# Kernel tuning notes

Hardware: AMD Instinct MI355X
Metric: run time of the kernel (lower is better)

The kernel has to match this reference:

```python
"""Hybrid diffusion / flow-matching backbone: 2 interleaved layers over latent tokens with a context prefix.

Layer i uses token mixer (i mod 2): 0 = differential attention (Diff-Transformer) with 2-D axial rotary
positions on the latent grid; 1 = FNet-style Fourier mixing over 8 channel groups. Every layer is followed
by a dense SwiGLU FFN. Every sub-layer uses sandwich RMSNorm (pre and post) with adaLN shift/scale/gate from
SiLU(c) (latent tokens) or SiLU(c_ctx) (context tokens) through the layer's linear map.
Context tokens share the trunk weights, read only context tokens, carry no position; latent queries attend
in one softmax to all latent keys plus all context keys.

Inputs:  x (BATCH, SEQ, D_MODEL), c (BATCH, D_MODEL), ctx (BATCH, CTX_LEN, D_MODEL), c_ctx (D_MODEL,), weights.
Output:  latent stream (BATCH, SEQ, D_MODEL).
"""
import math
import jax, jax.numpy as jnp
from jax import lax

D_MODEL = 2048
BATCH = 4
SEQ = 4096
DEPTH = 2

GRID_W = 64
CTX_LEN = 256
N_MIXERS = 2
N_ATTN_LAYERS = (DEPTH + N_MIXERS - 1) // N_MIXERS
N_FOURIER_LAYERS = DEPTH // N_MIXERS
HEAD_DIM = 64
VALUE_DIM = 2 * HEAD_DIM
N_HEADS = D_MODEL // VALUE_DIM
Q_WIDTH = N_HEADS * 2 * HEAD_DIM
ATTN_WIDTH = N_HEADS * VALUE_DIM
ATTN_SCALE = HEAD_DIM ** -0.5
Q_BLOCK = 128
ROPE_THETA = 10000.0
ROPE_FREQS = HEAD_DIM // 4
FOURIER_GROUPS = 8
FOURIER_WIDTH = D_MODEL
FOURIER_GROUP_DIM = FOURIER_WIDTH // FOURIER_GROUPS
FFN_HIDDEN = ((8 * D_MODEL // 3 + 255) // 256) * 256
RMS_EPS = 1e-6


def rms_norm(x, g):
    xf = x.astype(jnp.float32)
    y = xf * lax.rsqrt(jnp.mean(xf * xf, axis=-1, keepdims=True) + RMS_EPS)
    return (y * g.astype(jnp.float32)).astype(x.dtype)


def ada_params(cond, w_mod, b_mod):
    m = jax.nn.silu(cond) @ w_mod + b_mod
    return jnp.split(m[..., None, :], 6, axis=-1)


def modulate(h, shift, scale):
    return h * (1.0 + scale) + shift


def axial_rope_tables(n_tokens):
    rows_count = n_tokens // GRID_W
    row = jnp.repeat(jnp.arange(rows_count), GRID_W)
    col = jnp.tile(jnp.arange(GRID_W), rows_count)
    inv_freq = ROPE_THETA ** (-jnp.arange(ROPE_FREQS, dtype=jnp.float32) / ROPE_FREQS)
    ang = jnp.stack([row[:, None] * inv_freq, col[:, None] * inv_freq], axis=1)
    return jnp.cos(ang), jnp.sin(ang)


def apply_axial_rope(x, cos, sin):
    xs = x.reshape(x.shape[:-1] + (2, 2, ROPE_FREQS))
    xa, xb = xs[..., 0, :], xs[..., 1, :]
    c = cos[None, :, None, None].astype(x.dtype)
    s = sin[None, :, None, None].astype(x.dtype)
    out = jnp.stack([xa * c - xb * s, xb * c + xa * s], axis=-2)
    return out.reshape(x.shape)


def diff_attention(h_lat, h_ctx, w_qkv, w_o, lam, subln_g, lambda_init, cos, sin, with_ctx_queries):
    B, N, _ = h_lat.shape
    Lc = h_ctx.shape[1]
    lf = lam.astype(jnp.float32)
    lam_full = jnp.exp(jnp.sum(lf[0] * lf[1])) - jnp.exp(jnp.sum(lf[2] * lf[3])) + lambda_init

    q_l, k_l, v_l = jnp.split(h_lat @ w_qkv, [Q_WIDTH, 2 * Q_WIDTH], axis=-1)
    q_l = apply_axial_rope(q_l.reshape(B, N, N_HEADS, 2, HEAD_DIM), cos, sin)
    k_l = apply_axial_rope(k_l.reshape(B, N, N_HEADS, 2, HEAD_DIM), cos, sin)
    v_l = v_l.reshape(B, N, N_HEADS, VALUE_DIM)
    k_c, v_c = jnp.split(h_ctx @ w_qkv[:, Q_WIDTH:], 2, axis=-1)
    k_c = k_c.reshape(B, Lc, N_HEADS, 2, HEAD_DIM)
    v_c = v_c.reshape(B, Lc, N_HEADS, VALUE_DIM)
    k_all = jnp.concatenate([k_l, k_c], axis=1)
    v_all = jnp.concatenate([v_l, v_c], axis=1)

    def attend(q, k, v):
        s = jnp.einsum('bqhcd,bkhcd->bhcqk', q, k).astype(jnp.float32) * ATTN_SCALE
        p = jax.nn.softmax(s, axis=-1)
        a = (p[:, :, 0] - lam_full * p[:, :, 1]).astype(v.dtype)
        o = jnp.einsum('bhqk,bkhe->bqhe', a, v)
        o = rms_norm(o, subln_g) * (1.0 - lambda_init)
        return o.reshape(o.shape[0], o.shape[1], ATTN_WIDTH)

    n_blocks = N // Q_BLOCK
    q_blocks = q_l.reshape(B, n_blocks, Q_BLOCK, N_HEADS, 2, HEAD_DIM).swapaxes(0, 1)
    o_l = lax.map(lambda qb: attend(qb, k_all, v_all), q_blocks)
    y_l = o_l.swapaxes(0, 1).reshape(B, N, ATTN_WIDTH) @ w_o
    y_c = None
    if with_ctx_queries:
        q_c = (h_ctx @ w_qkv[:, :Q_WIDTH]).reshape(B, Lc, N_HEADS, 2, HEAD_DIM)
        y_c = attend(q_c, k_c, v_c) @ w_o
    return y_l, y_c


def fourier_mix(h, w_in, w_out):
    B, N, _ = h.shape
    u = (h @ w_in).reshape(B, N, FOURIER_GROUPS, FOURIER_GROUP_DIM).astype(jnp.float32)
    f = jnp.fft.fft2(u, axes=(1, 3), norm='ortho').real
    return f.astype(h.dtype).reshape(B, N, FOURIER_WIDTH) @ w_out


def swiglu(h, w_gu, w_down):
    g, u = jnp.split(h @ w_gu, 2, axis=-1)
    return (jax.nn.silu(g) * u) @ w_down


def setup_inputs(seed: int = 0) -> dict:
    key = jax.random.key(seed)
    ks = jax.random.split(key, 16)
    nrm = jax.random.normal
    D = D_MODEL
    return {
        'x': nrm(ks[0], (BATCH, SEQ, D), jnp.float32),
        'c': nrm(ks[1], (BATCH, D), jnp.float32),
        'ctx': nrm(ks[2], (BATCH, CTX_LEN, D), jnp.float32),
        'c_ctx': nrm(ks[3], (D,), jnp.float32),
        'mod_w': nrm(ks[4], (DEPTH, D, 6 * D), jnp.float32) * (0.5 * D ** -0.5),
        'mod_b': 0.01 * nrm(ks[5], (DEPTH, 6 * D), jnp.float32),
        'norm_g': 1.0 + 0.05 * nrm(ks[6], (DEPTH, 4, D), jnp.float32),
        'ffn_w_gu': nrm(ks[7], (DEPTH, D, 2 * FFN_HIDDEN), jnp.float32) * D ** -0.5,
        'ffn_w_down': nrm(ks[8], (DEPTH, FFN_HIDDEN, D), jnp.float32) * FFN_HIDDEN ** -0.5,
        'attn_w_qkv': nrm(ks[9], (N_ATTN_LAYERS, D, 2 * Q_WIDTH + ATTN_WIDTH), jnp.float32) * D ** -0.5,
        'attn_w_o': nrm(ks[10], (N_ATTN_LAYERS, ATTN_WIDTH, D), jnp.float32) * ATTN_WIDTH ** -0.5,
        'attn_lambda': 0.1 * nrm(ks[11], (N_ATTN_LAYERS, 4, HEAD_DIM), jnp.float32),
        'attn_subln_g': 1.0 + 0.05 * nrm(ks[12], (N_ATTN_LAYERS, VALUE_DIM), jnp.float32),
        'four_w_in': nrm(ks[13], (N_FOURIER_LAYERS, D, FOURIER_WIDTH), jnp.float32) * D ** -0.5,
        'four_w_out': nrm(ks[14], (N_FOURIER_LAYERS, FOURIER_WIDTH, D), jnp.float32) * FOURIER_WIDTH ** -0.5,
    }


def reference(x, c, ctx, c_ctx, mod_w, mod_b, norm_g, ffn_w_gu, ffn_w_down, attn_w_qkv, attn_w_o,
              attn_lambda, attn_subln_g, four_w_in, four_w_out):
    n_tokens = x.shape[1]
    cos, sin = axial_rope_tables(n_tokens)
    x_c = ctx
    last_ctx_reader = max(i for i in range(DEPTH) if i % N_MIXERS == 0)
    for i in range(DEPTH):
        j = i // N_MIXERS
        is_attn = (i % N_MIXERS) == 0
        ctx_update = i < last_ctx_reader
        need_h_c = ctx_update or (is_attn and i <= last_ctx_reader)
        g = norm_g[i]
        sh1, sc1, gt1, sh2, sc2, gt2 = ada_params(c, mod_w[i], mod_b[i])
        h_l = modulate(rms_norm(x, g[0]), sh1, sc1)
        if need_h_c:
            csh1, csc1, cgt1, csh2, csc2, cgt2 = ada_params(c_ctx, mod_w[i], mod_b[i])
            h_c = modulate(rms_norm(x_c, g[0]), csh1, csc1)
        if is_attn:
            lambda_init = 0.8 - 0.6 * math.exp(-0.3 * i)
            y_l, y_c = diff_attention(h_l, h_c, attn_w_qkv[j], attn_w_o[j], attn_lambda[j], attn_subln_g[j],
                                      lambda_init, cos, sin, ctx_update)
        else:
            y_l = fourier_mix(h_l, four_w_in[j], four_w_out[j])
            y_c = fourier_mix(h_c, four_w_in[j], four_w_out[j]) if ctx_update else None
        x = x + gt1 * rms_norm(y_l, g[1])
        x = x + gt2 * rms_norm(swiglu(modulate(rms_norm(x, g[2]), sh2, sc2), ffn_w_gu[i], ffn_w_down[i]), g[3])
        if ctx_update:
            x_c = x_c + cgt1 * rms_norm(y_c, g[1])
            x_c = x_c + cgt2 * rms_norm(swiglu(modulate(rms_norm(x_c, g[2]), csh2, csc2), ffn_w_gu[i], ffn_w_down[i]), g[3])
    return x
```

## Files before the change

kernel.hip:

```cpp
#include <hip/hip_runtime.h>
#include <hip/hip_cooperative_groups.h>
#include <cstdio>
#include <cstdint>
namespace cg = cooperative_groups;

#define LAS __attribute__((address_space(3)))
typedef unsigned short bf16_t;
typedef short bf16x8 __attribute__((ext_vector_type(8)));
typedef short s16x4 __attribute__((ext_vector_type(4)));
typedef float f32x4 __attribute__((ext_vector_type(4)));
typedef float f32x2 __attribute__((ext_vector_type(2)));
typedef float f32x16 __attribute__((ext_vector_type(16)));
typedef unsigned u32x4 __attribute__((ext_vector_type(4)));
typedef unsigned u32x2 __attribute__((ext_vector_type(2)));

constexpr int D = 2048, NB = 4, SEQ = 4096, M = NB * SEQ, LC = 256, MC = NB * LC, MT = M + MC;
constexpr int NH = 16, HD = 64, VD = 128, NQKV = 6144, FF = 5632, NGU = 2 * FF, SK = SEQ + LC;
constexpr float RMS_EPS = 1e-6f;
constexpr float QSCALE = 0.125f * 1.4426950408889634f;

constexpr size_t MiB = 1u << 20;
constexpr size_t WS_ADA = 1 * MiB;
constexpr size_t WS_ROPE = 1 * MiB + 768 * 1024;
constexpr size_t WS_D1 = 2 * MiB;
// ... 7 lines not shown
constexpr size_t WS_WGU = 51 * MiB;
constexpr size_t WS_WDN = 139 * MiB;
constexpr size_t WS_HB = 183 * MiB;
constexpr size_t WS_YB = 251 * MiB;
constexpr size_t WS_R = 315 * MiB;
constexpr size_t WS_Q = WS_R;
constexpr size_t WS_K = WS_R + 64 * MiB;
constexpr size_t WS_V = WS_R + 132 * MiB;
constexpr size_t WS_O = WS_R + 200 * MiB;
constexpr size_t WS_HID = WS_R;
constexpr size_t WS_U = WS_R + 200 * MiB;
constexpr size_t WS_A2 = WS_R;
constexpr size_t WS_X = WS_R + 128 * MiB;
constexpr size_t WS_F = WS_R;
constexpr size_t WS_XR = WS_R + 264 * MiB;
constexpr size_t WS_END = WS_R + 328 * MiB;

constexpr int LDS_BYTES = 147456;

typedef __bf16 bf16x2_t __attribute__((ext_vector_type(2)));
__device__ __forceinline__ unsigned cvt_pk_bf16(float lo, float hi) { const f32x2 v = {lo, hi}; const bf16x2_t b = __builtin_convertvector(v, bf16x2_t); return __builtin_bit_cast(unsigned, b); }
__device__ __forceinline__ float bf2f(unsigned short b) { return __uint_as_float(((unsigned)b) << 16); }
__device__ __forceinline__ float bflo(unsigned w) { return __uint_as_float(w << 16); }
__device__ __forceinline__ float bfhi(unsigned w) { return __uint_as_float(w & 0xffff0000u); }
__device__ __forceinline__ float wave_sum(float v) {
#pragma unroll
    for (int o = 1; o < 64; o <<= 1) v += __shfl_xor(v, o);
    return v;
}
__device__ __forceinline__ float silu_f(float v) { return v / (1.f + __expf(-v)); }

// ... 133 lines not shown
        const int L = i * G + c; if (L >= nU) return false;
        size_t z = 0; asm volatile("" : "+s"(z));
        u.pm = 0; u.pn = L; u.aoff = z; u.boff = (size_t)L * BM * ldb * 2; u.coff = 0; return true;
    }
};
struct SchedChan {
    int G, c;
    __device__ __forceinline__ bool next(int i, Unit& u) const {
        const int L = i * G + c; if (L >= 512) return false;
        u.pm = L >> 3; u.pn = L & 7;
        size_t z = 0; asm volatile("" : "+s"(z));
        u.aoff = ((size_t)u.pm * BM * 4096 + u.pn * 512) * 2; u.boff = z; u.coff = (size_t)u.pm * BM * D + u.pn * BM; return true;
    }
};

struct EpiPlain {
    bf16_t* O; int ldc;
    __device__ __forceinline__ void operator()(const f32x4 (&acc)[2][2][4][2], const Unit& u, int wr, int wc, int fr, int fq) const {
        bf16_t* base = O + u.coff + (size_t)(wr * 64 + fr) * ldc + wc * 32 + 8 * fq;
#pragma unroll
        for (int ai = 0; ai < 2; ++ai)
#pragma unroll
            for (int m = 0; m < 4; ++m) { bf16_t* rowp = base + (size_t)(ai * HALF + m * 16) * ldc;
#pragma unroll
                for (int bj = 0; bj < 2; ++bj) { const f32x4 v0 = acc[ai][bj][m][0], v1 = acc[ai][bj][m][1];
                    u32x4 w; w.x = cvt_pk_bf16(v0[0], v0[1]); w.y = cvt_pk_bf16(v0[2], v0[3]); w.z = cvt_pk_bf16(v1[0], v1[1]); w.w = cvt_pk_bf16(v1[2], v1[3]);
                    *(u32x4*)(rowp + bj * HALF) = w; } }
    }
};
struct EpiSwiGLU {
// ... 35 lines not shown
    }
};
struct EpiFft2 {
    bf16_t* X;
    __device__ __forceinline__ void operator()(const f32x4 (&acc)[2][2][4][2], const Unit& u, int wr, int wc, int fr, int fq) const {
        const int bk = u.pn >> 3, b = bk >> 5, k1p = bk & 31, gq = u.pn & 7;
#pragma unroll
        for (int ai = 0; ai < 2; ++ai)
#pragma unroll
            for (int m = 0; m < 4; ++m) { const int k2 = 16 * m + fr, tok = b * SEQ + 2 * k1p + ai + 64 * k2;
                bf16_t* rowp = X + (size_t)tok * 4096 + gq * 512 + wr * 256 + wc * 32 + 8 * fq;
#pragma unroll
                for (int bj = 0; bj < 2; ++bj) { const f32x4 v0 = acc[ai][bj][m][0], v1 = acc[ai][bj][m][1];
                    u32x4 w; w.x = cvt_pk_bf16(v0[0], v0[1]); w.y = cvt_pk_bf16(v0[2], v0[3]); w.z = cvt_pk_bf16(v1[0], v1[1]); w.w = cvt_pk_bf16(v1[2], v1[3]);
                    *(u32x4*)(rowp + bj * HALF) = w; } }
    }
};
struct EpiQKV {
    bf16_t *Q, *K, *V; const float* rope;
    __device__ __forceinline__ void operator()(const f32x4 (&acc)[2][2][4][2], const Unit& u, int wr, int wc, int fr, int fq) const {
        const int sec = u.pn >> 3, h0 = (u.pn & 7) * 2;
        const bool latent = u.pm < 64;
        const int b = latent ? (u.pm >> 4) : (u.pm - 64);
        const int tok0 = (latent ? (u.pm & 15) * 256 : SEQ) + wr * 64 + fr;
        const int cm = wc >> 1, axis = wc & 1;
#pragma unroll
        for (int ai = 0; ai < 2; ++ai)
#pragma unroll
            for (int m = 0; m < 4; ++m) {
                const int tok = tok0 + ai * HALF + m * 16;
// ... 16 lines not shown
    }
};
}

namespace att {
constexpr int NT = SK / 64;
constexpr int PD = 3, NS = PD + 1;
constexpr int KSL = 16384, VSL = 16384;
constexpr int KR = 0, VR = NS * KSL;
constexpr int XCH = 0, OST = 65536, SUBG = 132 * 1024, LAMO = SUBG + 512;
static_assert(VR + NS * VSL <= SUBG, "attention rings overlap the constants");
constexpr float THR = 8.f;
__device__ __forceinline__ float xmax(float v) { auto rr = __builtin_amdgcn_permlane32_swap(__float_as_uint(v), __float_as_uint(v), false, false); return fmaxf(__uint_as_float(rr[0]), __uint_as_float(rr[1])); }
__device__ __forceinline__ float xsum(float v) { auto rr = __builtin_amdgcn_permlane32_swap(__float_as_uint(v), __float_as_uint(v), false, false); return __uint_as_float(rr[0]) + __uint_as_float(rr[1]); }
#define MX3(a, b, c) __builtin_fmaxf(__builtin_fmaxf((a), (b)), (c))

__device__ __forceinline__ void attn_unit(int b, int h, int qb, const bf16_t* Q, const bf16_t* K, const bf16_t* V, bf16_t* O, LAS unsigned char* lds) {
    int tid = threadIdx.x; asm volatile("" : "+v"(tid));
    const int lane = tid & 63, r32 = lane & 31, hi = lane >> 5; const int wid = __builtin_amdgcn_readfirstlane(tid >> 6);
    const int cm = wid >> 2, wq = wid & 3;
    const bf16_t* Qp = Q + ((size_t)(((b * NH + h) * 2 + cm) * SEQ + qb * 128 + wq * 32 + r32)) * HD + hi * 8;
    const int kkey = tid >> 3;
    const bf16_t* K0g = K + ((size_t)((b * NH + h) * 2) * SK) * HD + (size_t)kkey * HD + (((tid & 7) ^ ((kkey >> 1) & 7)) * 8);
    const bf16_t* K1g = K0g + (size_t)SK * HD;
    const bf16_t* Vg0 = V + (size_t)((b * NH + h) * SK) * VD + (size_t)((((tid >> 6) & 3) * 16) + ((tid >> 2) & 15)) * VD + (tid >> 8) * 32 + (tid & 3) * 8;
    const bf16_t* Vg1 = Vg0 + 64;
    const unsigned wbase = (unsigned)wid * 1024u;
    const unsigned lds_base = (unsigned)(size_t)lds;
    const int toff = (qb * 17) % NT;
#define GLDS16(gsrc, ldsoff) do { unsigned keep_; const unsigned dst_ = (unsigned)__builtin_amdgcn_readfirstlane((int)(lds_base + (ldsoff))); \
// ... 16 lines not shown
    int kro4[4];
#pragma unroll
    for (int d0 = 0; d0 < 4; ++d0) kro4[d0] = cm * 8192 + r32 * 128 + (((2 * d0 + hi) ^ ((r32 >> 1) & 7)) * 16);
    const int vro = VR + ((lane >> 4) & 1) * 32 + (lane & 3) * 8 + (4 * hi + ((lane & 15) >> 2)) * 64;
#define ATT_QK(P0, P1, so) do { P0 = (f32x16){}; P1 = (f32x16){}; _Pragma("unroll") for (int d0 = 0; d0 < 4; ++d0) { \
        const bf16x8 k0_ = *(const LAS bf16x8*)(lds + (so) + kro4[d0]); const bf16x8 k1_ = *(const LAS bf16x8*)(lds + (so) + kro4[d0] + 4096); \
        P0 = __builtin_amdgcn_mfma_f32_32x32x16_bf16(k0_, qr[d0], P0, 0, 0, 0); P1 = __builtin_amdgcn_mfma_f32_32x32x16_bf16(k1_, qr[d0], P1, 0, 0, 0); } } while (0)
    f32x16 pA0, pA1, pB0, pB1;
    ATT_WAITBAR(10);
    ATT_QK(pA0, pA1, KR);
    { float a_ = -1e30f;
#pragma unroll
      for (int j = 0; j < 16; ++j) a_ = MX3(a_, pA0[j], pA1[j]);
      mrun = xmax(a_);
#pragma unroll
      for (int j = 0; j < 16; ++j) { pA0[j] = __builtin_amdgcn_exp2f(pA0[j] - mrun); pA1[j] = __builtin_amdgcn_exp2f(pA1[j] - mrun); } }
    f32x16 negm;
#pragma unroll
    for (int j = 0; j < 16; ++j) negm[j] = -mrun;
    ATT_WAITBAR(0);
    bf16x8 kf[8];
#pragma unroll
    for (int d0 = 0; d0 < 4; ++d0) { kf[2 * d0] = *(const LAS bf16x8*)(lds + KR + 1 * KSL + kro4[d0]); kf[2 * d0 + 1] = *(const LAS bf16x8*)(lds + KR + 1 * KSL + kro4[d0] + 4096); }
    asm volatile("s_waitcnt lgkmcnt(0)" ::: "memory"); __builtin_amdgcn_s_barrier();
    int sl0 = 0, sl1 = 1;
#define SBAR() __builtin_amdgcn_sched_barrier(0)
#define VTR(ks, eb, half) __builtin_bit_cast(s16x4, __builtin_amdgcn_ds_read_tr16_b64_v4i16((LAS s16x4*)(lds + sl0 * VSL + vro + (eb) * 4096 + (ks) * 1024 + (half) * 512)))
#define ATT_STEP(P0, P1, N0, N1, t, FIRST) do { \
        if (FIRST) { ATT_DMAK((t) + 4, sl0); ATT_DMAK((t) + 5, sl1); ATT_DMAV((t) + 2, (sl1 == NS - 1 ? 0 : sl1 + 1)); ATT_DMAV((t) + 3, (sl0 == 0 ? NS - 1 : sl0 - 1)); } \
        const int sl2_ = (sl1 == NS - 1) ? 0 : sl1 + 1; \
        s16x4 vl_[4][4], vh_[4][4]; \
        _Pragma("unroll") for (int eb = 0; eb < 4; ++eb) { vl_[0][eb] = VTR(0, eb, 0); vh_[0][eb] = VTR(0, eb, 1); } \
        SBAR(); \
        float ls_ = 0.f; unsigned w0_[8], w1_[8]; \
        _Pragma("unroll") for (int i = 0; i < 8; ++i) { \
            if (i == 0)            N0 = __builtin_amdgcn_mfma_f32_32x32x16_bf16(kf[i], qr[i >> 1], negm, 0, 0, 0); \
            else if (i == 1)       N1 = __builtin_amdgcn_mfma_f32_32x32x16_bf16(kf[i], qr[i >> 1], negm, 0, 0, 0); \
            else if ((i & 1) == 0) N0 = __builtin_amdgcn_mfma_f32_32x32x16_bf16(kf[i], qr[i >> 1], N0, 0, 0, 0); \
            else                   N1 = __builtin_amdgcn_mfma_f32_32x32x16_bf16(kf[i], qr[i >> 1], N1, 0, 0, 0); \
            ls_ += (P0[2 * i] + P0[2 * i + 1]) + (P1[2 * i] + P1[2 * i + 1]); \
            w0_[i] = cvt_pk_bf16(P0[2 * i], P0[2 * i + 1]); w1_[i] = cvt_pk_bf16(P1[2 * i], P1[2 * i + 1]); \
            SBAR(); } \
        lsum += ls_; \
        bf16x8 pa_[4]; \
        pa_[0] = __builtin_bit_cast(bf16x8, (u32x4){w0_[0], w0_[1], w0_[2], w0_[3]}); pa_[1] = __builtin_bit_cast(bf16x8, (u32x4){w0_[4], w0_[5], w0_[6], w0_[7]}); \
        pa_[2] = __builtin_bit_cast(bf16x8, (u32x4){w1_[0], w1_[1], w1_[2], w1_[3]}); pa_[3] = __builtin_bit_cast(bf16x8, (u32x4){w1_[4], w1_[5], w1_[6], w1_[7]}); \
        float al_ = 1.f; bool resc_ = false; float mxn_ = -1e30f; \
        _Pragma("unroll") for (int ks = 0; ks < 4; ++ks) { \
            _Pragma("unroll") for (int eb = 0; eb < 4; ++eb) { \
                const bf16x8 vf_ = (bf16x8){vl_[ks][eb][0], vl_[ks][eb][1], vl_[ks][eb][2], vl_[ks][eb][3], vh_[ks][eb][0], vh_[ks][eb][1], vh_[ks][eb][2], vh_[ks][eb][3]}; \
                o[eb] = __builtin_amdgcn_mfma_f32_32x32x16_bf16(vf_, pa_[ks], o[eb], 0, 0, 0); \
                if (ks < 3) { vl_[ks + 1][eb] = VTR(ks + 1, eb, 0); vh_[ks + 1][eb] = VTR(ks + 1, eb, 1); } \
                if (ks == 0) { _Pragma("unroll") for (int j = 0; j < 4; ++j) mxn_ = MX3(mxn_, N0[eb * 4 + j], N1[eb * 4 + j]); } \
                if (ks == 1 || ks == 3) { const int i_ = (ks >> 1) * 4 + eb; \
                    N0[2 * i_] = __builtin_amdgcn_exp2f(N0[2 * i_]); N0[2 * i_ + 1] = __builtin_amdgcn_exp2f(N0[2 * i_ + 1]); \
                    N1[2 * i_] = __builtin_amdgcn_exp2f(N1[2 * i_]); N1[2 * i_ + 1] = __builtin_amdgcn_exp2f(N1[2 * i_ + 1]); } \
                if (ks == 2) { kf[2 * eb] = *(const LAS bf16x8*)(lds + KR + sl2_ * KSL + kro4[eb]); kf[2 * eb + 1] = *(const LAS bf16x8*)(lds + KR + sl2_ * KSL + kro4[eb] + 4096); } \
                SBAR(); } \
            if (ks == 0) { mxn_ = xmax(mxn_); \
                if ((t) + 1 < NT && __any(mxn_ > THR)) { const float dl_ = fmaxf(mxn_, 0.f); al_ = __builtin_amdgcn_exp2f(-dl_); mrun += dl_; lsum *= al_; resc_ = true; \
                    _Pragma("unroll") for (int j = 0; j < 16; ++j) { N0[j] -= dl_; N1[j] -= dl_; negm[j] = -mrun; } } \
                SBAR(); } } \
        if (resc_) { _Pragma("unroll") for (int e = 0; e < 4; ++e) _Pragma("unroll") for (int i = 0; i < 16; ++i) o[e][i] *= al_; } \
        SBAR(); \
        if (!(FIRST)) { asm volatile("s_waitcnt vmcnt(0) lgkmcnt(0)" ::: "memory"); __builtin_amdgcn_s_barrier(); } \
        SBAR(); \
        sl0 = sl1; sl1 = sl2_; \
    } while (0)
    if (cm == 1) __builtin_amdgcn_s_setprio(1);
    for (int t = 0; t < NT; t += 2) {
        ATT_STEP(pA0, pA1, pB0, pB1, t, true);
        ATT_STEP(pB0, pB1, pA0, pA1, t + 1, false);
    }
    __builtin_amdgcn_s_setprio(0);
    asm volatile("s_waitcnt vmcnt(0)" ::: "memory"); __builtin_amdgcn_s_barrier();
#undef SBAR
#undef VTR
#undef ATT_STEP
// ... 244 lines not shown
#define Wout ((bf16_t*)(WSB + WS_WOUT))
#define Wgu ((bf16_t*)(WSB + WS_WGU))
#define Wdn ((bf16_t*)(WSB + WS_WDN))
#define HB ((bf16_t*)(WSB + WS_HB))
#define YB ((bf16_t*)(WSB + WS_YB))
#define Qb ((bf16_t*)(WSB + WS_Q))
#define Kb ((bf16_t*)(WSB + WS_K))
#define Vb ((bf16_t*)(WSB + WS_V))
#define Ob ((bf16_t*)(WSB + WS_O))
#define HID ((bf16_t*)(WSB + WS_HID))
#define Ub ((bf16_t*)(WSB + WS_U))
#define A2b ((bf16_t*)(WSB + WS_A2))
#define Xb ((bf16_t*)(WSB + WS_X))
#define Fb ((bf16_t*)(WSB + WS_F))
#define XR ((bf16_t*)(WSB + WS_XR))

    for (int rep0 = 0; rep0 < REP_P0; ++rep0) {
        LAS float* sl = (LAS float*)(lds + 69632);
        LAS float* red = (LAS float*)lds;
        if (bx < 192) {
            for (int i = tid; i < 5 * D; i += 512) { const float cv = (i < 4 * D) ? a.c[i] : a.c_ctx[i - 4 * D]; sl[i] = silu_f(cv); }
            __syncthreads();
            for (int it = bx; it < 192; it += G) {
                const int layer = it / 96, n0 = (it % 96) * 128;
                const float* wp = a.mod_w + (size_t)layer * D * 6 * D + (size_t)(wave * 256) * 6 * D + n0 + lane * 2;
                float ac[5][2];
#pragma unroll
                for (int r = 0; r < 5; ++r) { ac[r][0] = 0.f; ac[r][1] = 0.f; }
#pragma unroll 8
                for (int k = 0; k < 256; ++k) { const f32x2 w = *(const f32x2*)(wp + (size_t)k * 6 * D);
// ... 48 lines not shown
    PH(0) { pg8::Gemm g{HB, Wqkv, D, D, D}; pg8::SchedQKV S{G, bx}; pg8::EpiQKV E{Qb, Kb, Vb, ROPE};
      pg8::gemm_phase(lds, g, S, E); }
    GRID_BAR();

    {
        if (tid < 128) ((LAS float*)(lds + att::SUBG))[tid] = a.subg[tid] * 0.8f;
        if (wave == 0) { const float p01 = wave_sum(a.lam[lane] * a.lam[64 + lane]), p23 = wave_sum(a.lam[128 + lane] * a.lam[192 + lane]);
            if (lane == 0) *(LAS float*)(lds + att::LAMO) = expf(p01) - expf(p23) + 0.2f; }
        __syncthreads();
        for (int rep = 0; rep < REP_ATT; ++rep)
        if (G == 256) { for (int i = 0; i < 8; ++i) { const int bh = (bx & 7) * 8 + i, qb = bx >> 3; att::attn_unit(bh >> 4, bh & 15, qb, Qb, Kb, Vb, Ob, lds); } }
        else { for (int u = bx; u < 2048; u += G) { const int bh = u >> 5, qb = u & 31; att::attn_unit(bh >> 4, bh & 15, qb, Qb, Kb, Vb, Ob, lds); } }
    }
    GRID_BAR();

    PH(1) { pg8::Gemm g{Ob, Wo, D, D, D}; pg8::SchedStd S{64, 8, G, bx, D, D, D}; pg8::EpiPlain E{YB, D}; pg8::gemm_phase(lds, g, S, E); }
    GRID_BAR();

    row_phase<true, true, false, true>(lane, gw, NGW, YB, a.x, XR, ADA, 2, a.norm_g + D, a.norm_g + 2 * D, 3, 4, HB, false);
    GRID_BAR();

    for (int repg = 0; repg < REP_GU; ++repg)
    PH(2) { pg8::Gemm g{HB, Wgu, D, D, D}; pg8::SchedStd S{64, 44, G, bx, D, D, 0}; pg8::EpiSwiGLU E{HID}; pg8::gemm_phase(lds, g, S, E); }
    GRID_BAR();
    PH(3) { pg8::Gemm g{HID, Wdn, FF, FF, FF}; pg8::SchedStd S{64, 8, G, bx, FF, FF, D}; pg8::EpiPlain E{YB, D}; pg8::gemm_phase(lds, g, S, E); }
    GRID_BAR();

    row_phase<true, true, true, true>(lane, gw, NGW, YB, XR, XR, ADA, 5, a.norm_g + 3 * D, a.norm_g + 4 * D, 0, 1, HB, true, ADA + (size_t)5 * 6 * D);
    GRID_BAR();

    PH(4) { pg8::Gemm g{Win, HB, D, D, D}; pg8::SchedInT S{G, bx}; pg8::EpiPlain E{Ub, SEQ}; pg8::gemm_phase(lds, g, S, E); }
    GRID_BAR();
    PH(5) { pg8::Gemm g{D1T, Ub, 128, 128, 128}; pg8::SchedCols S{G, bx, 1024, 128}; pg8::EpiFft1 E{A2b, TWT}; pg8::gemm_phase(lds, g, S, E); }
    GRID_BAR();
    PH(6) { pg8::Gemm g{D2T, A2b, 256, 256, 256}; pg8::SchedCols S{G, bx, 1024, 256}; pg8::EpiFft2 E{Xb}; pg8::gemm_phase(lds, g, S, E); }
    GRID_BAR();
    PH(10) { pg8::Gemm g{Xb, CS2, 4096, 512, 512}; pg8::SchedChan S{G, bx}; pg8::EpiPlain E{Fb, D}; pg8::gemm_phase(lds, g, S, E); }
    GRID_BAR();
    PH(7) { pg8::Gemm g{Fb, Wout, D, D, D}; pg8::SchedStd S{64, 8, G, bx, D, D, D}; pg8::EpiPlain E{YB, D}; pg8::gemm_phase(lds, g, S, E); }
    GRID_BAR();

    row_phase<true, true, true, true>(lane, gw, NGW, YB, XR, XR, ADA + (size_t)5 * 6 * D, 2, a.norm_g + 5 * D, a.norm_g + 6 * D, 3, 4, HB, false);
    GRID_BAR();

    PH(8) { pg8::Gemm g{HB, Wgu + (size_t)NGU * D, D, D, D}; pg8::SchedStd S{64, 44, G, bx, D, D, 0}; pg8::EpiSwiGLU E{HID}; pg8::gemm_phase(lds, g, S, E); }
    GRID_BAR();
    PH(9) { pg8::Gemm g{HID, Wdn + (size_t)D * FF, FF, FF, FF}; pg8::SchedStd S{64, 8, G, bx, FF, FF, D}; pg8::EpiPlain E{YB, D}; pg8::gemm_phase(lds, g, S, E); }
    GRID_BAR();

    row_phase<true, false, true, false>(lane, gw, NGW, YB, XR, a.out, ADA + (size_t)5 * 6 * D, 5, a.norm_g + 7 * D, nullptr, 0, 0, nullptr, false);
}

extern "C" void kernel_launch(void* const* d_in, const int* in_sizes, int n_in, void* d_out, int out_size, void* d_ws, size_t ws_size, hipStream_t stream) {
    static int grid = 0;
    if (grid == 0) {
        if (n_in != 15 || in_sizes[0] != M * D || out_size != M * D || ws_size < WS_END) {
            fprintf(stderr, "kernel_launch: unexpected shapes / workspace (n_in %d, in0 %d, out %d, ws %zu, need %zu)\n", n_in, n_in > 0 ? in_sizes[0] : -1, out_size, ws_size, (size_t)WS_END);
            grid = -1; return; }
        int dev = 0, cus = 0, per_cu = 0;
        hipGetDevice(&dev);
        hipDeviceGetAttribute(&cus, hipDeviceAttributeMultiprocessorCount, dev);
        if (hipFuncSetAttribute((const void*)fwd_megakernel, hipFuncAttributeMaxDynamicSharedMemorySize, LDS_BYTES) != hipSuccess) { fprintf(stderr, "kernel_launch: hipFuncSetAttribute failed\n"); grid = -1; return; }
        hipOccupancyMaxActiveBlocksPerMultiprocessor(&per_cu, (const void*)fwd_megakernel, 512, LDS_BYTES);
        if (per_cu < 1) { fprintf(stderr, "kernel_launch: occupancy query says %d blocks per CU\n", per_cu); per_cu = 1; }
        (void)hipGetLastError();
        grid = cus * 1;
    }
    if (grid < 0) return;
    if (hipMemsetAsync(d_ws, 0, 16384, stream) != hipSuccess) { fprintf(stderr, "kernel_launch: hipMemsetAsync of the barrier words failed\n"); return; }
    Args a{};
    a.x = (const float*)d_in[0]; a.c = (const float*)d_in[1]; a.ctx = (const float*)d_in[2]; a.c_ctx = (const float*)d_in[3];
    a.mod_w = (const float*)d_in[4]; a.mod_b = (const float*)d_in[5]; a.norm_g = (const float*)d_in[6]; a.w_gu = (const float*)d_in[7]; a.w_dn = (const float*)d_in[8];
    a.w_qkv = (const float*)d_in[9]; a.w_o = (const float*)d_in[10]; a.lam = (const float*)d_in[11]; a.subg = (const float*)d_in[12]; a.w_in = (const float*)d_in[13]; a.w_out = (const float*)d_in[14];
    a.out = (float*)d_out; a.ws = (unsigned char*)d_ws;
    void* args[] = {&a};
    hipError_t e = hipLaunchCooperativeKernel((const void*)fwd_megakernel, dim3(grid), dim3(512), args, LDS_BYTES, stream);
    if (e != hipSuccess) fprintf(stderr, "cooperative launch failed: %s (grid %d)\n", hipGetErrorString(e), grid);
}
```

Baseline: 4.193 ms.

## Fuse residual RMSNorm and adaLN into output GEMM epilogues via cross-block row exchange

When the grid has 256 blocks, the Wo, FFN-down and Fourier-out GEMMs switch to a panel schedule in which each 256-row panel's 8 column tiles run concurrently. Their epilogues compute per-row sum-of-squares partials and swap them through tagged global atomic slots, then apply post-norm, gated residual, the next pre-norm and modulation directly. This removes the separate row_phase passes, their grid barriers and the YB round trip through memory. The attention softmax row-sum is also restructured so part of it is accumulated from already-exponentiated scores later in the pipeline. The cost is spin-waiting on peer tiles (with a timeout flag), a larger memset for the slots, and a dependency on all 8 tiles of a panel being resident at once.

```diff
diff --git a/kernel.hip b/kernel.hip
--- a/kernel.hip
+++ b/kernel.hip
@@ -45,7 +45,12 @@
 constexpr size_t WS_X = WS_R + 128 * MiB;
 constexpr size_t WS_F = WS_R;
 constexpr size_t WS_XR = WS_R + 264 * MiB;
-constexpr size_t WS_END = WS_R + 328 * MiB;
+constexpr size_t WS_SLOT = WS_R + 328 * MiB;
+constexpr size_t WS_SLOT_BYTES = 2 * MiB;
+constexpr size_t WS_END = WS_R + 332 * MiB;
+constexpr size_t WS_XCNT = 32768;
+constexpr size_t WS_XTMO = 24576;
+constexpr size_t WS_ZERO_BYTES = 262144;
 
 constexpr int LDS_BYTES = 147456;
 
@@ -209,6 +214,16 @@
     }
 };
 
+struct SchedPanel {
+    int c, lda, ldb;
+    __device__ __forceinline__ bool next(int i, Unit& u) const {
+        if (i >= 2) return false;
+        const int xcd = c & 7, j = c >> 3;
+        u.pm = i * 32 + xcd * 4 + (j >> 3); u.pn = j & 7;
+        u.aoff = (size_t)u.pm * BM * lda * 2; u.boff = (size_t)u.pn * BM * ldb * 2; u.coff = 0; return true;
+    }
+};
+
 struct EpiPlain {
     bf16_t* O; int ldc;
     __device__ __forceinline__ void operator()(const f32x4 (&acc)[2][2][4][2], const Unit& u, int wr, int wc, int fr, int fq) const {
@@ -274,6 +289,120 @@
                 for (int bj = 0; bj < 2; ++bj) { const f32x4 v0 = acc[ai][bj][m][0], v1 = acc[ai][bj][m][1];
                     u32x4 w; w.x = cvt_pk_bf16(v0[0], v0[1]); w.y = cvt_pk_bf16(v0[2], v0[3]); w.z = cvt_pk_bf16(v1[0], v1[1]); w.w = cvt_pk_bf16(v1[2], v1[3]);
                     *(u32x4*)(rowp + bj * HALF) = w; } }
+    }
+};
+struct RowExchange {
+    unsigned long long* slots; unsigned tag; unsigned* tmo;
+    __device__ __forceinline__ void run(const float (&ssl)[2][4], const Unit& u, int wr, int wc, int fr, int fq, LAS unsigned char* xl, int wid, int lane) const {
+        LAS float* P = (LAS float*)xl;
+        LAS float* S = (LAS float*)(xl + 4096);
+#pragma unroll
+        for (int ai = 0; ai < 2; ++ai)
+#pragma unroll
+            for (int m = 0; m < 4; ++m) { float v = ssl[ai][m]; v += __shfl_xor(v, 16); v += __shfl_xor(v, 32);
+                if (fq == 0) P[(ai * HALF + wr * 64 + m * 16 + fr) * 4 + wc] = v; }
+        asm volatile("s_waitcnt lgkmcnt(0)" ::: "memory"); __builtin_amdgcn_s_barrier(); asm volatile("" ::: "memory");
+        const int row = wid * 32 + (lane & 31), half = lane >> 5;
+        unsigned long long* sl = slots + (size_t)(u.pm * BM + row) * 8;
+        if (lane < 32) { const float tot = (P[row * 4 + 0] + P[row * 4 + 1]) + (P[row * 4 + 2] + P[row * 4 + 3]);
+            __hip_atomic_store(sl + u.pn, ((unsigned long long)tag << 32) | __float_as_uint(tot), __ATOMIC_RELAXED, __HIP_MEMORY_SCOPE_AGENT); }
+        float t = 0.f; unsigned spins = 0u;
+        for (;;) {
+            const unsigned long long w0 = __hip_atomic_load(sl + 4 * half + 0, __ATOMIC_RELAXED, __HIP_MEMORY_SCOPE_AGENT), w1 = __hip_atomic_load(sl + 4 * half + 1, __ATOMIC_RELAXED, __HIP_MEMORY_SCOPE_AGENT);
+            const unsigned long long w2 = __hip_atomic_load(sl + 4 * half + 2, __ATOMIC_RELAXED, __HIP_MEMORY_SCOPE_AGENT), w3 = __hip_atomic_load(sl + 4 * half + 3, __ATOMIC_RELAXED, __HIP_MEMORY_SCOPE_AGENT);
+            const bool ok = ((unsigned)(w0 >> 32) == tag) & ((unsigned)(w1 >> 32) == tag) & ((unsigned)(w2 >> 32) == tag) & ((unsigned)(w3 >> 32) == tag);
+            t = (__uint_as_float((unsigned)w0) + __uint_as_float((unsigned)w1)) + (__uint_as_float((unsigned)w2) + __uint_as_float((unsigned)w3));
+            if (__all(ok)) break;
+            if (++spins > (1u << 16)) { if (lane == 0) __hip_atomic_store(tmo, 1u, __ATOMIC_RELAXED, __HIP_MEMORY_SCOPE_AGENT); break; }
+            __builtin_amdgcn_s_sleep(1);
+        }
+        t += __shfl_xor(t, 32);
+        if (lane < 32) S[row] = __builtin_amdgcn_rsqf(t * (1.f / D) + RMS_EPS);
+        asm volatile("s_waitcnt lgkmcnt(0)" ::: "memory"); __builtin_amdgcn_s_barrier(); asm volatile("" ::: "memory");
+    }
+};
+template <bool XIN_BF, bool HAS_H, bool OUT_F32>
+struct EpiNormRes {
+    const void* xin; bf16_t* xr; float* outf;
+    const float* gate; const float* gy;
+    bf16_t* hb; const float* gh; const float* sh; const float* sc; bool perm;
+    RowExchange e1, e2; LAS unsigned char* xl;
+    __device__ __forceinline__ void operator()(f32x4 (&acc)[2][2][4][2], const Unit& u, int wr, int wc, int fr, int fq) const {
+        int t2 = threadIdx.x; asm volatile("" : "+v"(t2)); const int wid = __builtin_amdgcn_readfirstlane(t2 >> 6), lane = t2 & 63;
+        const int b = u.pm >> 4, col0 = u.pn * BM + wc * 32 + 8 * fq;
+        const LAS float* S = (const LAS float*)(xl + 4096);
+        float ssl[2][4];
+#pragma unroll
+        for (int ai = 0; ai < 2; ++ai)
+#pragma unroll
+            for (int m = 0; m < 4; ++m) { float q = 0.f;
+#pragma unroll
+                for (int bj = 0; bj < 2; ++bj)
+#pragma unroll
+                    for (int n = 0; n < 2; ++n) { const f32x4 v = acc[ai][bj][m][n]; q += (v[0] * v[0] + v[1] * v[1]) + (v[2] * v[2] + v[3] * v[3]); }
+                ssl[ai][m] = q; }
+        u32x4 xb[2][4][2]; f32x4 xf[4][2][2];
+        const size_t offb = (size_t)(u.pm * BM + wr * 64 + fr) * D + col0;
+        if (XIN_BF) {
+#pragma unroll
+            for (int ai = 0; ai < 2; ++ai)
+#pragma unroll
+                for (int m = 0; m < 4; ++m)
+#pragma unroll
+                    for (int bj = 0; bj < 2; ++bj) xb[ai][m][bj] = *(const u32x4*)((const bf16_t*)xin + offb + (size_t)(ai * HALF + m * 16) * D + bj * HALF);
+        } else {
+#pragma unroll
+            for (int m = 0; m < 4; ++m)
+#pragma unroll
+                for (int bj = 0; bj < 2; ++bj) { xf[m][bj][0] = *(const f32x4*)((const float*)xin + offb + (size_t)(m * 16) * D + bj * HALF); xf[m][bj][1] = *(const f32x4*)((const float*)xin + offb + (size_t)(m * 16) * D + bj * HALF + 4); }
+        }
+        e1.run(ssl, u, wr, wc, fr, fq, xl, wid, lane);
+        f32x4 pa[2][2];
+#pragma unroll
+        for (int bj = 0; bj < 2; ++bj)
+#pragma unroll
+            for (int n = 0; n < 2; ++n) { const int c = col0 + bj * HALF + 4 * n; pa[bj][n] = *(const f32x4*)(gate + (size_t)b * 6 * D + c) * *(const f32x4*)(gy + c); }
+#pragma unroll
+        for (int ai = 0; ai < 2; ++ai) {
+#pragma unroll
+            for (int m = 0; m < 4; ++m) { const int r = ai * HALF + wr * 64 + m * 16 + fr; const float ry = S[r]; const size_t off = (size_t)(u.pm * BM + r) * D + col0; float q = 0.f;
+#pragma unroll
+                for (int bj = 0; bj < 2; ++bj) {
+                    f32x4 x0, x1;
+                    if (XIN_BF) { const u32x4 w = xb[ai][m][bj]; x0 = (f32x4){bflo(w.x), bfhi(w.x), bflo(w.y), bfhi(w.y)}; x1 = (f32x4){bflo(w.z), bfhi(w.z), bflo(w.w), bfhi(w.w)}; }
+                    else { x0 = xf[m][bj][0]; x1 = xf[m][bj][1]; }
+                    f32x4 v0 = x0 + pa[bj][0] * (acc[ai][bj][m][0] * ry), v1 = x1 + pa[bj][1] * (acc[ai][bj][m][1] * ry);
+                    if (OUT_F32) { *(f32x4*)(outf + off + bj * HALF) = v0; *(f32x4*)(outf + off + bj * HALF + 4) = v1; }
+                    else { u32x4 w; w.x = cvt_pk_bf16(v0[0], v0[1]); w.y = cvt_pk_bf16(v0[2], v0[3]); w.z = cvt_pk_bf16(v1[0], v1[1]); w.w = cvt_pk_bf16(v1[2], v1[3]);
+                        *(u32x4*)(xr + off + bj * HALF) = w;
+                        v0 = (f32x4){bflo(w.x), bfhi(w.x), bflo(w.y), bfhi(w.y)}; v1 = (f32x4){bflo(w.z), bfhi(w.z), bflo(w.w), bfhi(w.w)};
+                        q += ((v0[0] * v0[0] + v0[1] * v0[1]) + (v0[2] * v0[2] + v0[3] * v0[3])) + ((v1[0] * v1[0] + v1[1] * v1[1]) + (v1[2] * v1[2] + v1[3] * v1[3]));
+                        acc[ai][bj][m][0] = v0; acc[ai][bj][m][1] = v1; } }
+                ssl[ai][m] = q; }
+            if (!XIN_BF && ai == 0) {
+#pragma unroll
+                for (int m = 0; m < 4; ++m)
+#pragma unroll
+                    for (int bj = 0; bj < 2; ++bj) { xf[m][bj][0] = *(const f32x4*)((const float*)xin + offb + (size_t)(HALF + m * 16) * D + bj * HALF); xf[m][bj][1] = *(const f32x4*)((const float*)xin + offb + (size_t)(HALF + m * 16) * D + bj * HALF + 4); }
+            }
+        }
+        if (HAS_H) {
+            e2.run(ssl, u, wr, wc, fr, fq, xl, wid, lane);
+            f32x4 pb[2][2], pc[2][2];
+#pragma unroll
+            for (int bj = 0; bj < 2; ++bj)
+#pragma unroll
+                for (int n = 0; n < 2; ++n) { const int c = col0 + bj * HALF + 4 * n; pb[bj][n] = *(const f32x4*)(gh + c) * (*(const f32x4*)(sc + (size_t)b * 6 * D + c) + 1.f); pc[bj][n] = *(const f32x4*)(sh + (size_t)b * 6 * D + c); }
+#pragma unroll
+            for (int ai = 0; ai < 2; ++ai)
+#pragma unroll
+                for (int m = 0; m < 4; ++m) { const int r = ai * HALF + wr * 64 + m * 16 + fr; const float r1 = S[r];
+                    const int tok = (u.pm & 15) * BM + r; const size_t hrow = (size_t)b * SEQ + (perm ? (tok & 63) * 64 + (tok >> 6) : tok);
+#pragma unroll
+                    for (int bj = 0; bj < 2; ++bj) { const f32x4 h0 = acc[ai][bj][m][0] * r1 * pb[bj][0] + pc[bj][0], h1 = acc[ai][bj][m][1] * r1 * pb[bj][1] + pc[bj][1];
+                        u32x4 w; w.x = cvt_pk_bf16(h0[0], h0[1]); w.y = cvt_pk_bf16(h0[2], h0[3]); w.z = cvt_pk_bf16(h1[0], h1[1]); w.w = cvt_pk_bf16(h1[2], h1[3]);
+                        *(u32x4*)(hb + hrow * D + col0 + bj * HALF) = w; } }
+        }
     }
 };
 struct EpiQKV {
@@ -320,6 +449,7 @@
 __device__ __forceinline__ float xmax(float v) { auto rr = __builtin_amdgcn_permlane32_swap(__float_as_uint(v), __float_as_uint(v), false, false); return fmaxf(__uint_as_float(rr[0]), __uint_as_float(rr[1])); }
 __device__ __forceinline__ float xsum(float v) { auto rr = __builtin_amdgcn_permlane32_swap(__float_as_uint(v), __float_as_uint(v), false, false); return __uint_as_float(rr[0]) + __uint_as_float(rr[1]); }
 #define MX3(a, b, c) __builtin_fmaxf(__builtin_fmaxf((a), (b)), (c))
+__device__ __forceinline__ float fadd_s(float a, float b) { float r; asm("v_add_f32_e32 %0, %1, %2" : "=v"(r) : "v"(a), "v"(b)); return r; }
 
 __device__ __forceinline__ void attn_unit(int b, int h, int qb, const bf16_t* Q, const bf16_t* K, const bf16_t* V, bf16_t* O, LAS unsigned char* lds) {
     int tid = threadIdx.x; asm volatile("" : "+v"(tid));
@@ -366,7 +496,7 @@
       for (int j = 0; j < 16; ++j) a_ = MX3(a_, pA0[j], pA1[j]);
       mrun = xmax(a_);
 #pragma unroll
-      for (int j = 0; j < 16; ++j) { pA0[j] = __builtin_amdgcn_exp2f(pA0[j] - mrun); pA1[j] = __builtin_amdgcn_exp2f(pA1[j] - mrun); } }
+      for (int j = 0; j < 16; ++j) { pA0[j] = __builtin_amdgcn_exp2f(pA0[j] - mrun); pA1[j] = __builtin_amdgcn_exp2f(pA1[j] - mrun); lsum += pA0[j] + pA1[j]; } }
     f32x16 negm;
 #pragma unroll
     for (int j = 0; j < 16; ++j) negm[j] = -mrun;
@@ -384,29 +514,30 @@
         s16x4 vl_[4][4], vh_[4][4]; \
         _Pragma("unroll") for (int eb = 0; eb < 4; ++eb) { vl_[0][eb] = VTR(0, eb, 0); vh_[0][eb] = VTR(0, eb, 1); } \
         SBAR(); \
-        float ls_ = 0.f; unsigned w0_[8], w1_[8]; \
+        unsigned w0_[8], w1_[8]; float lsb_ = 0.f; \
         _Pragma("unroll") for (int i = 0; i < 8; ++i) { \
             if (i == 0)            N0 = __builtin_amdgcn_mfma_f32_32x32x16_bf16(kf[i], qr[i >> 1], negm, 0, 0, 0); \
             else if (i == 1)       N1 = __builtin_amdgcn_mfma_f32_32x32x16_bf16(kf[i], qr[i >> 1], negm, 0, 0, 0); \
             else if ((i & 1) == 0) N0 = __builtin_amdgcn_mfma_f32_32x32x16_bf16(kf[i], qr[i >> 1], N0, 0, 0, 0); \
             else                   N1 = __builtin_amdgcn_mfma_f32_32x32x16_bf16(kf[i], qr[i >> 1], N1, 0, 0, 0); \
-            ls_ += (P0[2 * i] + P0[2 * i + 1]) + (P1[2 * i] + P1[2 * i + 1]); \
+            if ((t) > 0) lsb_ = fadd_s(fadd_s(lsb_, P1[2 * i]), P1[2 * i + 1]); \
             w0_[i] = cvt_pk_bf16(P0[2 * i], P0[2 * i + 1]); w1_[i] = cvt_pk_bf16(P1[2 * i], P1[2 * i + 1]); \
             SBAR(); } \
-        lsum += ls_; \
+        lsum += lsb_; \
         bf16x8 pa_[4]; \
         pa_[0] = __builtin_bit_cast(bf16x8, (u32x4){w0_[0], w0_[1], w0_[2], w0_[3]}); pa_[1] = __builtin_bit_cast(bf16x8, (u32x4){w0_[4], w0_[5], w0_[6], w0_[7]}); \
         pa_[2] = __builtin_bit_cast(bf16x8, (u32x4){w1_[0], w1_[1], w1_[2], w1_[3]}); pa_[3] = __builtin_bit_cast(bf16x8, (u32x4){w1_[4], w1_[5], w1_[6], w1_[7]}); \
-        float al_ = 1.f; bool resc_ = false; float mxn_ = -1e30f; \
+        float al_ = 1.f; bool resc_ = false; float mxn_ = -1e30f, lsa_ = 0.f; \
         _Pragma("unroll") for (int ks = 0; ks < 4; ++ks) { \
             _Pragma("unroll") for (int eb = 0; eb < 4; ++eb) { \
                 const bf16x8 vf_ = (bf16x8){vl_[ks][eb][0], vl_[ks][eb][1], vl_[ks][eb][2], vl_[ks][eb][3], vh_[ks][eb][0], vh_[ks][eb][1], vh_[ks][eb][2], vh_[ks][eb][3]}; \
                 o[eb] = __builtin_amdgcn_mfma_f32_32x32x16_bf16(vf_, pa_[ks], o[eb], 0, 0, 0); \
                 if (ks < 3) { vl_[ks + 1][eb] = VTR(ks + 1, eb, 0); vh_[ks + 1][eb] = VTR(ks + 1, eb, 1); } \
                 if (ks == 0) { _Pragma("unroll") for (int j = 0; j < 4; ++j) mxn_ = MX3(mxn_, N0[eb * 4 + j], N1[eb * 4 + j]); } \
-                if (ks == 1 || ks == 3) { const int i_ = (ks >> 1) * 4 + eb; \
+                if (ks == 1 || ks == 2) { const int i_ = (ks - 1) * 4 + eb; \
                     N0[2 * i_] = __builtin_amdgcn_exp2f(N0[2 * i_]); N0[2 * i_ + 1] = __builtin_amdgcn_exp2f(N0[2 * i_ + 1]); \
                     N1[2 * i_] = __builtin_amdgcn_exp2f(N1[2 * i_]); N1[2 * i_ + 1] = __builtin_amdgcn_exp2f(N1[2 * i_ + 1]); } \
+                if (ks == 3) { lsa_ = fadd_s(fadd_s(fadd_s(fadd_s(lsa_, N0[4 * eb]), N0[4 * eb + 1]), N0[4 * eb + 2]), N0[4 * eb + 3]); } \
                 if (ks == 2) { kf[2 * eb] = *(const LAS bf16x8*)(lds + KR + sl2_ * KSL + kro4[eb]); kf[2 * eb + 1] = *(const LAS bf16x8*)(lds + KR + sl2_ * KSL + kro4[eb] + 4096); } \
                 SBAR(); } \
             if (ks == 0) { mxn_ = xmax(mxn_); \
@@ -414,6 +545,7 @@
                     _Pragma("unroll") for (int j = 0; j < 16; ++j) { N0[j] -= dl_; N1[j] -= dl_; negm[j] = -mrun; } } \
                 SBAR(); } } \
         if (resc_) { _Pragma("unroll") for (int e = 0; e < 4; ++e) _Pragma("unroll") for (int i = 0; i < 16; ++i) o[e][i] *= al_; } \
+        if ((t) + 1 < NT) lsum += lsa_;               \
         SBAR(); \
         if (!(FIRST)) { asm volatile("s_waitcnt vmcnt(0) lgkmcnt(0)" ::: "memory"); __builtin_amdgcn_s_barrier(); } \
         SBAR(); \
@@ -688,6 +820,10 @@
 #define Xb ((bf16_t*)(WSB + WS_X))
 #define Fb ((bf16_t*)(WSB + WS_F))
 #define XR ((bf16_t*)(WSB + WS_XR))
+#define XSLOT(e) ((unsigned long long*)(WSB + WS_SLOT) + (size_t)((e) & 1) * M * 8)
+#define XCNT(e) ((unsigned*)(WSB + WS_XCNT) + (size_t)(e) * 64 * 64)
+#define XTMO ((unsigned*)(WSB + WS_XTMO))
+#define XLDS (lds + 131072)
 
     for (int rep0 = 0; rep0 < REP_P0; ++rep0) {
         LAS float* sl = (LAS float*)(lds + 69632);
@@ -766,20 +902,32 @@
     }
     GRID_BAR();
 
-    PH(1) { pg8::Gemm g{Ob, Wo, D, D, D}; pg8::SchedStd S{64, 8, G, bx, D, D, D}; pg8::EpiPlain E{YB, D}; pg8::gemm_phase(lds, g, S, E); }
-    GRID_BAR();
-
-    row_phase<true, true, false, true>(lane, gw, NGW, YB, a.x, XR, ADA, 2, a.norm_g + D, a.norm_g + 2 * D, 3, 4, HB, false);
-    GRID_BAR();
+    if (G == 256) {
+        PH(1) { pg8::Gemm g{Ob, Wo, D, D, D}; pg8::SchedPanel S{bx, D, D};
+            pg8::EpiNormRes<false, true, false> E{a.x, XR, nullptr, ADA + 2 * D, a.norm_g + D, HB, a.norm_g + 2 * D, ADA + 3 * D, ADA + 4 * D, false, {XSLOT(0), 1u, XTMO}, {XSLOT(1), 2u, XTMO}, XLDS};
+            pg8::gemm_phase(lds, g, S, E); }
+        GRID_BAR();
+    } else {
+        PH(1) { pg8::Gemm g{Ob, Wo, D, D, D}; pg8::SchedStd S{64, 8, G, bx, D, D, D}; pg8::EpiPlain E{YB, D}; pg8::gemm_phase(lds, g, S, E); }
+        GRID_BAR();
+        row_phase<true, true, false, true>(lane, gw, NGW, YB, a.x, XR, ADA, 2, a.norm_g + D, a.norm_g + 2 * D, 3, 4, HB, false);
+        GRID_BAR();
+    }
 
     for (int repg = 0; repg < REP_GU; ++repg)
     PH(2) { pg8::Gemm g{HB, Wgu, D, D, D}; pg8::SchedStd S{64, 44, G, bx, D, D, 0}; pg8::EpiSwiGLU E{HID}; pg8::gemm_phase(lds, g, S, E); }
     GRID_BAR();
-    PH(3) { pg8::Gemm g{HID, Wdn, FF, FF, FF}; pg8::SchedStd S{64, 8, G, bx, FF, FF, D}; pg8::EpiPlain E{YB, D}; pg8::gemm_phase(lds, g, S, E); }
-    GRID_BAR();
-
-    row_phase<true, true, true, true>(lane, gw, NGW, YB, XR, XR, ADA, 5, a.norm_g + 3 * D, a.norm_g + 4 * D, 0, 1, HB, true, ADA + (size_t)5 * 6 * D);
-    GRID_BAR();
+    if (G == 256) {
+        PH(3) { pg8::Gemm g{HID, Wdn, FF, FF, FF}; pg8::SchedPanel S{bx, FF, FF}; const float* ada1 = ADA + (size_t)5 * 6 * D;
+            pg8::EpiNormRes<true, true, false> E{XR, XR, nullptr, ADA + 5 * D, a.norm_g + 3 * D, HB, a.norm_g + 4 * D, ada1, ada1 + D, true, {XSLOT(2), 3u, XTMO}, {XSLOT(3), 4u, XTMO}, XLDS};
+            pg8::gemm_phase(lds, g, S, E); }
+        GRID_BAR();
+    } else {
+        PH(3) { pg8::Gemm g{HID, Wdn, FF, FF, FF}; pg8::SchedStd S{64, 8, G, bx, FF, FF, D}; pg8::EpiPlain E{YB, D}; pg8::gemm_phase(lds, g, S, E); }
+        GRID_BAR();
+        row_phase<true, true, true, true>(lane, gw, NGW, YB, XR, XR, ADA, 5, a.norm_g + 3 * D, a.norm_g + 4 * D, 0, 1, HB, true, ADA + (size_t)5 * 6 * D);
+        GRID_BAR();
+    }
 
     PH(4) { pg8::Gemm g{Win, HB, D, D, D}; pg8::SchedInT S{G, bx}; pg8::EpiPlain E{Ub, SEQ}; pg8::gemm_phase(lds, g, S, E); }
     GRID_BAR();
@@ -789,18 +937,29 @@
     GRID_BAR();
     PH(10) { pg8::Gemm g{Xb, CS2, 4096, 512, 512}; pg8::SchedChan S{G, bx}; pg8::EpiPlain E{Fb, D}; pg8::gemm_phase(lds, g, S, E); }
     GRID_BAR();
-    PH(7) { pg8::Gemm g{Fb, Wout, D, D, D}; pg8::SchedStd S{64, 8, G, bx, D, D, D}; pg8::EpiPlain E{YB, D}; pg8::gemm_phase(lds, g, S, E); }
-    GRID_BAR();
-
-    row_phase<true, true, true, true>(lane, gw, NGW, YB, XR, XR, ADA + (size_t)5 * 6 * D, 2, a.norm_g + 5 * D, a.norm_g + 6 * D, 3, 4, HB, false);
-    GRID_BAR();
+    if (G == 256) {
+        PH(7) { pg8::Gemm g{Fb, Wout, D, D, D}; pg8::SchedPanel S{bx, D, D}; const float* ada1 = ADA + (size_t)5 * 6 * D;
+            pg8::EpiNormRes<true, true, false> E{XR, XR, nullptr, ada1 + 2 * D, a.norm_g + 5 * D, HB, a.norm_g + 6 * D, ada1 + 3 * D, ada1 + 4 * D, false, {XSLOT(4), 5u, XTMO}, {XSLOT(5), 6u, XTMO}, XLDS};
+            pg8::gemm_phase(lds, g, S, E); }
+        GRID_BAR();
+    } else {
+        PH(7) { pg8::Gemm g{Fb, Wout, D, D, D}; pg8::SchedStd S{64, 8, G, bx, D, D, D}; pg8::EpiPlain E{YB, D}; pg8::gemm_phase(lds, g, S, E); }
+        GRID_BAR();
+        row_phase<true, true, true, true>(lane, gw, NGW, YB, XR, XR, ADA + (size_t)5 * 6 * D, 2, a.norm_g + 5 * D, a.norm_g + 6 * D, 3, 4, HB, false);
+        GRID_BAR();
+    }
 
     PH(8) { pg8::Gemm g{HB, Wgu + (size_t)NGU * D, D, D, D}; pg8::SchedStd S{64, 44, G, bx, D, D, 0}; pg8::EpiSwiGLU E{HID}; pg8::gemm_phase(lds, g, S, E); }
     GRID_BAR();
-    PH(9) { pg8::Gemm g{HID, Wdn + (size_t)D * FF, FF, FF, FF}; pg8::SchedStd S{64, 8, G, bx, FF, FF, D}; pg8::EpiPlain E{YB, D}; pg8::gemm_phase(lds, g, S, E); }
-    GRID_BAR();
-
-    row_phase<true, false, true, false>(lane, gw, NGW, YB, XR, a.out, ADA + (size_t)5 * 6 * D, 5, a.norm_g + 7 * D, nullptr, 0, 0, nullptr, false);
+    if (G == 256) {
+        PH(9) { pg8::Gemm g{HID, Wdn + (size_t)D * FF, FF, FF, FF}; pg8::SchedPanel S{bx, FF, FF}; const float* ada1 = ADA + (size_t)5 * 6 * D;
+            pg8::EpiNormRes<true, false, true> E{XR, nullptr, a.out, ada1 + 5 * D, a.norm_g + 7 * D, nullptr, nullptr, nullptr, nullptr, false, {XSLOT(6), 7u, XTMO}, {XSLOT(6), 7u, XTMO}, XLDS};
+            pg8::gemm_phase(lds, g, S, E); }
+    } else {
+        PH(9) { pg8::Gemm g{HID, Wdn + (size_t)D * FF, FF, FF, FF}; pg8::SchedStd S{64, 8, G, bx, FF, FF, D}; pg8::EpiPlain E{YB, D}; pg8::gemm_phase(lds, g, S, E); }
+        GRID_BAR();
+        row_phase<true, false, true, false>(lane, gw, NGW, YB, XR, a.out, ADA + (size_t)5 * 6 * D, 5, a.norm_g + 7 * D, nullptr, 0, 0, nullptr, false);
+    }
 }
 
 extern "C" void kernel_launch(void* const* d_in, const int* in_sizes, int n_in, void* d_out, int out_size, void* d_ws, size_t ws_size, hipStream_t stream) {
@@ -819,7 +978,8 @@
         grid = cus * 1;
     }
     if (grid < 0) return;
-    if (hipMemsetAsync(d_ws, 0, 16384, stream) != hipSuccess) { fprintf(stderr, "kernel_launch: hipMemsetAsync of the barrier words failed\n"); return; }
+    if (hipMemsetAsync((unsigned char*)d_ws + WS_SLOT, 0, WS_SLOT_BYTES, stream) != hipSuccess) { fprintf(stderr, "kernel_launch: hipMemsetAsync of the exchange slots failed\n"); return; }
+    if (hipMemsetAsync(d_ws, 0, WS_ZERO_BYTES, stream) != hipSuccess) { fprintf(stderr, "kernel_launch: hipMemsetAsync of the barrier words failed\n"); return; }
     Args a{};
     a.x = (const float*)d_in[0]; a.c = (const float*)d_in[1]; a.ctx = (const float*)d_in[2]; a.c_ctx = (const float*)d_in[3];
     a.mod_w = (const float*)d_in[4]; a.mod_b = (const float*)d_in[5]; a.norm_g = (const float*)d_in[6]; a.w_gu = (const float*)d_in[7]; a.w_dn = (const float*)d_in[8];
```

After: 4.133 ms. No clear change (-1.4%).
